# Optimization experiments

Hardware: AMD Instinct MI355X
Metric: run time of the kernel (lower is better)

Reference implementation:

```python
import math
import jax
import jax.numpy as jnp
from jax import lax

D_MODEL = 1024
BATCH = 8
SEQ = 4096
DEPTH = 4

GRID_W = 64
CTX_LEN = 256
N_MIXERS = 2
HEAD_DIM = 64
RWKV_HEADS = D_MODEL // HEAD_DIM
DECAY_LORA = 64
AAA_LORA = 64
MV_LORA = 32
GATE_LORA = 160
N_MIX_COEF = 6
DIFF_HEADS = D_MODEL // (2 * HEAD_DIM)
D_FF = 4 * D_MODEL
Q_BLOCK = 128
ROPE_THETA = 10000.0
ROPE_PAIRS = HEAD_DIM // 4
NORM_EPS = 1e-6
SUBLN_EPS = 1e-5
GN_EPS = 64e-5
N_RWKV = (DEPTH + 1) // 2
N_DIFF = DEPTH // 2
N_VRES = N_RWKV - 1


def _rmsnorm(x, g, eps=NORM_EPS):
    xf = x.astype(jnp.float32)
    y = xf * lax.rsqrt(jnp.mean(jnp.square(xf), axis=-1, keepdims=True) + eps)
    return (y * g).astype(x.dtype)


def _modulate(h, shift, scale):
    return h * (1 + scale) + shift


def _sqrelu_mlp(h, w1, w2):
    return jnp.square(jax.nn.relu(h @ w1)) @ w2


def _rope_tables(L):
    rows = L // GRID_W
    row = jnp.repeat(jnp.arange(rows, dtype=jnp.int32), GRID_W)
    col = jnp.tile(jnp.arange(GRID_W, dtype=jnp.int32), rows)
    inv = ROPE_THETA ** (-jnp.arange(ROPE_PAIRS, dtype=jnp.float32) / ROPE_PAIRS)
    ang_r = row.astype(jnp.float32)[:, None] * inv[None, :]
    ang_c = col.astype(jnp.float32)[:, None] * inv[None, :]
    return (jnp.cos(ang_r), jnp.sin(ang_r), jnp.cos(ang_c), jnp.sin(ang_c))


def _rope_half(x, cos, sin):
    x1, x2 = jnp.split(x, 2, axis=-1)
    return jnp.concatenate([x1 * cos - x2 * sin, x1 * sin + x2 * cos], axis=-1)


def _rope2d(x, rope):
    cos_r, sin_r, cos_c, sin_c = rope
    xr, xc = jnp.split(x, 2, axis=-1)
    return jnp.concatenate([_rope_half(xr, cos_r, sin_r), _rope_half(xc, cos_c, sin_c)], axis=-1).astype(x.dtype)


def _token_shift(h):
    z = jnp.zeros_like(h[:, :1])
    prev = jnp.concatenate([z, h[:, :-1]], axis=1)
    nxt = jnp.concatenate([h[:, 1:], z], axis=1)
    return 0.5 * (prev + nxt) - h


def _rwkv_features(h, mix, w_rkv, w0, w1, w2, a0, a1, a2, g1, g2, k_k, k_a, vres):
    B, T, _ = h.shape
    xx = _token_shift(h)
    xr, xw, xk, xv, xa, xg = (h + xx * mix[m] for m in range(N_MIX_COEF))
    r, k, v = jnp.einsum('sbtd,sde->sbte', jnp.stack([xr, xk, xv]), w_rkv)
    decays = tuple(
        jnp.exp(-jnp.exp(-jax.nn.softplus(-(w0[d] + jnp.tanh(xw @ w1[d]) @ w2[d]).astype(jnp.float32)) - 0.5))
        for d in range(2))
    gates = tuple(jax.nn.sigmoid(xg @ g1[d]) @ g2[d] for d in range(2))
    a = jax.nn.sigmoid(a0 + (xa @ a1) @ a2)
    if vres is not None:
        v_first, v0, v1, v2 = vres
        v = v + (v_first - v) * jax.nn.sigmoid(v0 + (xv @ v1) @ v2)
    kk = (k * k_k).reshape(B, T, RWKV_HEADS, HEAD_DIM)
    inv_norm = lax.rsqrt(jnp.maximum(jnp.sum(jnp.square(kk.astype(jnp.float32)), -1, keepdims=True), 1e-24))
    kk = (kk * inv_norm.astype(kk.dtype)).reshape(B, T, D_MODEL)
    k = k * (1 + (a - 1) * k_a)
    return (r, k, v, kk, a, decays, gates)


def _wkv_scan(r, decay, k, v, a_vec, b_vec, s0, reverse):
    B, T, _ = r.shape

    def to_steps(t):
        return jnp.moveaxis(t.astype(jnp.float32).reshape(B, T, RWKV_HEADS, HEAD_DIM), 1, 0)

    def step(S, inp):
        r_t, w_t, k_t, v_t, a_t, b_t = inp
        sa = jnp.einsum('bhvk,bhk->bhv', S, a_t)
        S = S * w_t[:, :, None, :] + sa[..., None] * b_t[:, :, None, :] + v_t[..., None] * k_t[:, :, None, :]
        return S, jnp.einsum('bhvk,bhk->bhv', S, r_t)

    s_fin, o = lax.scan(step, s0, tuple(to_steps(t) for t in (r, decay, k, v, a_vec, b_vec)), reverse=reverse)
    return s_fin, jnp.moveaxis(o, 0, 1).reshape(B, T, D_MODEL)


def _group_norm(o, g, b):
    B, T, _ = o.shape
    oh = o.astype(jnp.float32).reshape(B, T, RWKV_HEADS, HEAD_DIM)
    mu = jnp.mean(oh, axis=-1, keepdims=True)
    var = jnp.mean(jnp.square(oh - mu), axis=-1, keepdims=True)
    on = ((oh - mu) * lax.rsqrt(var + GN_EPS)).reshape(B, T, D_MODEL)
    return on * g + b


def _rwkv_output(f, o_f, o_b, r_k, ln_g, ln_b, w_o):
    r, k, v, _, _, _, gates = f
    B, T, _ = r.shape
    hs = (B, T, RWKV_HEADS, HEAD_DIM)
    bonus = (jnp.sum((r * k).reshape(hs) * r_k, axis=-1, keepdims=True) * v.reshape(hs)).reshape(B, T, D_MODEL)
    y_f = (_group_norm(o_f, ln_g, ln_b).astype(r.dtype) + bonus) * gates[0]
    y_b = (_group_norm(o_b, ln_g, ln_b).astype(r.dtype) + bonus) * gates[1]
    return (y_f + y_b) @ w_o


def _scan_dir(f, d, s_init, reverse):
    r, k, v, kk, a, decays, _ = f
    return _wkv_scan(r, decays[d], k, v, -kk, kk * a, s_init, reverse)


def _rwkv_mixer(h_lat, h_ctx, feat_params, out_params, vres_lat, vres_ctx, need_ctx_out):
    f_ctx = _rwkv_features(h_ctx, *feat_params, vres_ctx)
    f_lat = _rwkv_features(h_lat, *feat_params, vres_lat)
    s0 = jnp.zeros((h_lat.shape[0], RWKV_HEADS, HEAD_DIM, HEAD_DIM), jnp.float32)
    s_cf, o_cf = _scan_dir(f_ctx, 0, s0, False)
    _, o_lf = _scan_dir(f_lat, 0, s_cf, False)
    s_cb, o_cb = _scan_dir(f_ctx, 1, s0, True)
    _, o_lb = _scan_dir(f_lat, 1, s_cb, True)
    y_lat = _rwkv_output(f_lat, o_lf.astype(h_lat.dtype), o_lb.astype(h_lat.dtype), *out_params)
    y_ctx = _rwkv_output(f_ctx, o_cf.astype(h_ctx.dtype), o_cb.astype(h_ctx.dtype), *out_params) if need_ctx_out else None
    return y_lat, y_ctx, f_lat[2], f_ctx[2]


def _diff_attention(h_lat, h_ctx, w_qkv, w_o, lq1, lk1, lq2, lk2, subln_g, lambda_init, rope, need_ctx_out):
    B, L, _ = h_lat.shape

    def project(h):
        T = h.shape[1]
        q, k, v = jnp.split(h @ w_qkv, 3, axis=-1)
        q = q.reshape(B, T, DIFF_HEADS, 2, HEAD_DIM).transpose(0, 2, 3, 1, 4)
        k = k.reshape(B, T, DIFF_HEADS, 2, HEAD_DIM).transpose(0, 2, 3, 1, 4)
        v = v.reshape(B, T, DIFF_HEADS, 2 * HEAD_DIM).transpose(0, 2, 1, 3)
        return q, k, v

    q_l, k_l, v_l = project(h_lat)
    _, k_c, v_c = project(h_ctx) if not need_ctx_out else (None, None, None)
    if need_ctx_out:
        q_c, k_c, v_c = project(h_ctx)
    q_l = _rope2d(q_l, rope)
    k_l = _rope2d(k_l, rope)
    lam = (jnp.exp(jnp.sum(lq1 * lk1).astype(jnp.float32)) - jnp.exp(jnp.sum(lq2 * lk2).astype(jnp.float32))
           + lambda_init)
    scale = HEAD_DIM ** -0.5

    def combine(s):
        p = jax.nn.softmax(s.astype(jnp.float32) * scale, axis=-1)
        return p[:, :, 0] - lam * p[:, :, 1]

    def head_out(o):
        T = o.shape[1]
        o = _rmsnorm(o, subln_g, SUBLN_EPS) * (1 - lambda_init)
        return o.reshape(B, T, D_MODEL) @ w_o

    k_all = jnp.concatenate([k_l, k_c], axis=3)
    v_all = jnp.concatenate([v_l, v_c], axis=2)
    nb = L // Q_BLOCK
    q_blocks = q_l.reshape(B, DIFF_HEADS, 2, nb, Q_BLOCK, HEAD_DIM).transpose(3, 0, 1, 2, 4, 5)

    def block(qb):
        a = combine(jnp.einsum('bhsqd,bhskd->bhsqk', qb, k_all))
        return jnp.einsum('bhqk,bhkv->bhqv', a.astype(v_all.dtype), v_all)

    o_l = lax.map(block, q_blocks)
    o_l = o_l.transpose(1, 0, 3, 2, 4).reshape(B, L, DIFF_HEADS, 2 * HEAD_DIM)
    y_lat = head_out(o_l)
    y_ctx = None
    if need_ctx_out:
        a_c = combine(jnp.einsum('bhsqd,bhskd->bhsqk', q_c, k_c))
        o_c = jnp.einsum('bhqk,bhkv->bhqv', a_c.astype(v_c.dtype), v_c).transpose(0, 2, 1, 3)
        y_ctx = head_out(o_c)
    return y_lat, y_ctx


def setup_inputs(seed: int = 0) -> dict:
    key = jax.random.key(seed)
    ks = iter(jax.random.split(key, 48))
    D = D_MODEL

    def nrm(shape, s):
        return jax.random.normal(next(ks), shape, jnp.float32) * s

    def uni(shape, lo, hi):
        return jax.random.uniform(next(ks), shape, jnp.float32, lo, hi)

    return {
        'x': nrm((BATCH, SEQ, D), 1.0),
        'c': nrm((BATCH, D), 1.0),
        'ctx': nrm((BATCH, CTX_LEN, D), 1.0),
        'c_ctx': nrm((D,), 1.0),
        'ada_w': nrm((DEPTH, D, 6 * D), 0.5 * D ** -0.5),
        'ada_b': nrm((DEPTH, 6 * D), 0.01),
        'norm_g': 1.0 + nrm((DEPTH, 2, D), 0.02),
        'final_g': 1.0 + nrm((D,), 0.02),
        'rw_mix': uni((N_RWKV, N_MIX_COEF, D), 0.0, 1.0),
        'rw_w_rkv': nrm((N_RWKV, 3, D, D), D ** -0.5),
        'rw_w0': uni((N_RWKV, 2, D), -6.0, -1.0),
        'rw_w1': nrm((N_RWKV, 2, D, DECAY_LORA), D ** -0.5),
        'rw_w2': nrm((N_RWKV, 2, DECAY_LORA, D), 0.1 * DECAY_LORA ** -0.5),
        'rw_a0': nrm((N_RWKV, D), 0.1),
        'rw_a1': nrm((N_RWKV, D, AAA_LORA), D ** -0.5),
        'rw_a2': nrm((N_RWKV, AAA_LORA, D), 0.1 * AAA_LORA ** -0.5),
        'rw_g1': nrm((N_RWKV, 2, D, GATE_LORA), D ** -0.5),
        'rw_g2': nrm((N_RWKV, 2, GATE_LORA, D), GATE_LORA ** -0.5),
        'rw_kk': 0.85 + nrm((N_RWKV, D), 0.02),
        'rw_ka': 1.0 + nrm((N_RWKV, D), 0.02),
        'rw_rk': nrm((N_RWKV, RWKV_HEADS, HEAD_DIM), 0.1),
        'rw_ln_g': 1.0 + nrm((N_RWKV, D), 0.02),
        'rw_ln_b': nrm((N_RWKV, D), 0.01),
        'rw_w_o': nrm((N_RWKV, D, D), D ** -0.5),
        'rw_v0': 1.0 + nrm((N_VRES, D), 0.02),
        'rw_v1': nrm((N_VRES, D, MV_LORA), D ** -0.5),
        'rw_v2': nrm((N_VRES, MV_LORA, D), 0.1 * MV_LORA ** -0.5),
        'da_w_qkv': nrm((N_DIFF, D, 3 * D), D ** -0.5),
        'da_w_o': nrm((N_DIFF, D, D), D ** -0.5),
        'da_lq1': nrm((N_DIFF, HEAD_DIM), 0.1),
        'da_lk1': nrm((N_DIFF, HEAD_DIM), 0.1),
        'da_lq2': nrm((N_DIFF, HEAD_DIM), 0.1),
        'da_lk2': nrm((N_DIFF, HEAD_DIM), 0.1),
        'da_subln_g': 1.0 + nrm((N_DIFF, 2 * HEAD_DIM), 0.02),
        'mlp_w1': nrm((DEPTH, D, D_FF), D ** -0.5),
        'mlp_w2': nrm((DEPTH, D_FF, D), D_FF ** -0.5),
    }


def reference(x, c, ctx, c_ctx, ada_w, ada_b, norm_g, final_g,
              rw_mix, rw_w_rkv, rw_w0, rw_w1, rw_w2, rw_a0, rw_a1, rw_a2,
              rw_g1, rw_g2, rw_kk, rw_ka, rw_rk, rw_ln_g, rw_ln_b, rw_w_o,
              rw_v0, rw_v1, rw_v2,
              da_w_qkv, da_w_o, da_lq1, da_lk1, da_lq2, da_lk2, da_subln_g,
              mlp_w1, mlp_w2):
    L = x.shape[1]
    rope = _rope_tables(L)
    xc = ctx
    v_first_lat = None
    v_first_ctx = None
    for i in range(DEPTH):
        last = i == DEPTH - 1
        mod_lat = (jax.nn.silu(c) @ ada_w[i] + ada_b[i])[:, None, :]
        mod_ctx = jax.nn.silu(c_ctx) @ ada_w[i] + ada_b[i]
# ... rest of the reference not shown
```

## Files before the change

kernel.hip:

```cpp
#include <hip/hip_runtime.h>
#include <hip/hip_cooperative_groups.h>
#include <cstdio>
namespace cg = cooperative_groups;

#define DI __device__ __forceinline__
typedef unsigned short bf16_t;
using bf16x8 = __attribute__((ext_vector_type(8))) short;
using f32x16 = __attribute__((ext_vector_type(16))) float;
typedef __bf16 bfv2 __attribute__((ext_vector_type(2)));
typedef float fv2 __attribute__((ext_vector_type(2)));
#define MFMA32(a, b, c) __builtin_amdgcn_mfma_f32_32x32x16_bf16((a), (b), (c), 0, 0, 0)

constexpr int D = 1024, NB = 8, SL = 4096, CL = 256;
constexpr int NLAT = NB * SL, NCTX = NB * CL, NTOK = NLAT + NCTX;
constexpr int HROWS = NTOK / 2;
constexpr int TK = SL + CL;
constexpr size_t MiB = 1048576;
constexpr size_t OFF_W = 0, OFF_XC = 36 * MiB, OFF_MODS = 44 * MiB, OFF_MISC = 45 * MiB, OFF_VF = 46 * MiB, OFF_TR = 114 * MiB;
constexpr size_t W_RKV = 0;
constexpr size_t W_L1 = W_RKV + 3072ull * 2048;
constexpr size_t W_W2 = W_L1 + 640ull * 2048;
constexpr size_t W_A2 = W_W2 + 2ull * 65536;
constexpr size_t W_G2 = W_A2 + 65536;
constexpr size_t W_V2 = W_G2 + 2ull * 196608;
constexpr size_t W_WO = W_V2 + 65536;
constexpr size_t W_M1 = W_WO + 1048576;
constexpr size_t W_M2 = W_M1 + 4194304;
constexpr size_t W_QKV = 0;
constexpr size_t HALF_ARR = (size_t)HROWS * 1024 * 2;
constexpr size_t TR_HX = 0;
constexpr size_t TR_T1 = 2 * HALF_ARR;
constexpr size_t TR_R = TR_T1 + (size_t)HROWS * 640 * 2;
// ... 21 lines not shown
DI float sigmoidf_(float x) { return 1.f / (1.f + __expf(-x)); }
DI float wave_sum(float v) {
#pragma unroll
  for (int o = 32; o > 0; o >>= 1) v += __shfl_xor(v, o);
  return v;
}
template <int N> DI float ror_add(float x) { return x + __builtin_bit_cast(float, __builtin_amdgcn_mov_dpp(__builtin_bit_cast(int, x), 0x120 + N, 0xf, 0xf, true)); }
DI float rowsum16(float x) { x = ror_add<8>(x); x = ror_add<4>(x); x = ror_add<2>(x); x = ror_add<1>(x); return x; }

DI int opaque_tid() { int t = threadIdx.x; asm volatile("" : "+v"(t)); return t; }
DI float* resid_row(const P& p, int gr) { return gr < NLAT ? p.out + (size_t)gr * D : (float*)(p.ws + OFF_XC) + (size_t)(gr - NLAT) * D; }
DI int mod_row(int gr) { return gr < NLAT ? gr / SL : 8; }
DI const float* mods_ptr(const P& p, int layer, int mrow) { return (const float*)(p.ws + OFF_MODS) + ((size_t)layer * 9 + mrow) * 6144; }
DI int half_gtile(int hf, int lt) { return lt < 128 ? hf * 128 + lt : 256 + hf * 8 + (lt - 128); }
DI int first_tile(int base) { int g = gridDim.x; int s = (int)blockIdx.x - (base % g); if (s < 0) s += g; return s; }
DI float lambda_init(int layer) { return 0.8f - 0.6f * expf(-0.3f * (float)layer); }

DI void phase_init(const P& p, char* smem) {
  const int tidx = opaque_tid();
  const int tid = tidx;
  float* sc = (float*)smem;
  float* mods = (float*)(p.ws + OFF_MODS);
  for (int item = blockIdx.x; item < 96; item += gridDim.x) {
    const int layer = item / 24, cb = item % 24;
    __syncthreads();
    for (int i = tid; i < 9 * 1024; i += 256) {
      int r = i >> 10, k = i & 1023;
      float v = r < 8 ? p.c[r * 1024 + k] : p.c_ctx[k];
      sc[i] = v / (1.f + expf(-v));
    }
// ... 36 lines not shown
    misc[4096 + tid] = 0.f;
    if (tid < 2) {
      float s1 = 0.f, s2 = 0.f;
      for (int k = 0; k < 64; k++) { s1 += p.da_lq1[tid * 64 + k] * p.da_lk1[tid * 64 + k]; s2 += p.da_lq2[tid * 64 + k] * p.da_lk2[tid * 64 + k]; }
      misc[2048 + tid] = expf(s1) - expf(s2) + lambda_init(2 * tid + 1);
    }
  }
  const size_t n4 = (size_t)NLAT * D / 4, c4 = (size_t)NCTX * D / 4;
  const float4* xs = (const float4*)p.x; float4* xo = (float4*)p.out;
  for (size_t i = (size_t)blockIdx.x * 256 + tid; i < n4; i += (size_t)gridDim.x * 256) xo[i] = xs[i];
  const float4* cs = (const float4*)p.ctx; float4* co = (float4*)(p.ws + OFF_XC);
  for (size_t i = (size_t)blockIdx.x * 256 + tid; i < c4; i += (size_t)gridDim.x * 256) co[i] = cs[i];
}

DI void conv_mat(const float* __restrict__ src, int K, int N, bf16_t* __restrict__ dst, int ldd, int koff, const float* __restrict__ scale,
                 int Kp, int Np, float* sm, int& base) {
  const int tidx = opaque_tid();
  const int tid = tidx;
  const int tk = Kp / 64, tn = Np / 64, nt = tk * tn;
  for (int t = first_tile(base); t < nt; t += gridDim.x) {
    const int k0 = (t / tn) * 64, n0 = (t % tn) * 64;
    __syncthreads();
#pragma unroll
    for (int i = 0; i < 4; i++) {
      int kr = (tid >> 4) + 16 * i, nc = (tid & 15) * 4;
      float4 v = make_float4(0.f, 0.f, 0.f, 0.f);
      if (src != nullptr && k0 + kr < K && n0 + nc < N) {
        v = *(const float4*)(src + (size_t)(k0 + kr) * N + n0 + nc);
        if (scale) { float s = scale[k0 + kr]; v.x *= s; v.y *= s; v.z *= s; v.w *= s; }
      }
      sm[kr * 65 + nc + 0] = v.x; sm[kr * 65 + nc + 1] = v.y; sm[kr * 65 + nc + 2] = v.z; sm[kr * 65 + nc + 3] = v.w;
    }
    __syncthreads();
    const int n = tid >> 2, kb = (tid & 3) * 16;
    unsigned o[8];
#pragma unroll
    for (int i = 0; i < 8; i++) o[i] = pack2(sm[(kb + 2 * i) * 65 + n], sm[(kb + 2 * i + 1) * 65 + n]);
    uint4* dp = (uint4*)(dst + (size_t)(n0 + n) * ldd + koff + k0 + kb);
    dp[0] = make_uint4(o[0], o[1], o[2], o[3]);
    dp[1] = make_uint4(o[4], o[5], o[6], o[7]);
  }
  base += nt;
}

DI void phase_conv(const P& p, int layer, char* smem) {
  float* sm = (float*)smem;
  bf16_t* W = (bf16_t*)(p.ws + OFF_W);
  int base = 0;
  const int j = layer / 2;
  if ((layer & 1) == 0) {
    const int mixsel[3] = {0, 2, 3};
    for (int s = 0; s < 3; s++) {
      const float* src = p.rw_w_rkv + ((size_t)j * 3 + s) * 1048576;
      conv_mat(src, 1024, 1024, W + W_RKV + (size_t)s * 1024 * 2048, 2048, 0, nullptr, 1024, 1024, sm, base);
      conv_mat(src, 1024, 1024, W + W_RKV + (size_t)s * 1024 * 2048, 2048, 1024, p.rw_mix + ((size_t)j * 6 + mixsel[s]) * 1024, 1024, 1024, sm, base);
    }
    for (int pass = 0; pass < 2; pass++) {
      const int ko = pass * 1024;
      const float* m1 = pass ? p.rw_mix + ((size_t)j * 6 + 1) * 1024 : nullptr;
      const float* m4 = pass ? p.rw_mix + ((size_t)j * 6 + 4) * 1024 : nullptr;
      const float* m5 = pass ? p.rw_mix + ((size_t)j * 6 + 5) * 1024 : nullptr;
      const float* m3 = pass ? p.rw_mix + ((size_t)j * 6 + 3) * 1024 : nullptr;
      bf16_t* L1 = W + W_L1;
      conv_mat(p.rw_w1 + ((size_t)j * 2 + 0) * 65536, 1024, 64, L1 + 0ull * 2048, 2048, ko, m1, 1024, 64, sm, base);
      conv_mat(p.rw_w1 + ((size_t)j * 2 + 1) * 65536, 1024, 64, L1 + 64ull * 2048, 2048, ko, m1, 1024, 64, sm, base);
      conv_mat(p.rw_a1 + (size_t)j * 65536, 1024, 64, L1 + 128ull * 2048, 2048, ko, m4, 1024, 64, sm, base);
      conv_mat(p.rw_g1 + ((size_t)j * 2 + 0) * 163840, 1024, 160, L1 + 192ull * 2048, 2048, ko, m5, 1024, 192, sm, base);
      conv_mat(p.rw_g1 + ((size_t)j * 2 + 1) * 163840, 1024, 160, L1 + 384ull * 2048, 2048, ko, m5, 1024, 192, sm, base);
      conv_mat(j > 0 ? p.rw_v1 + (size_t)(j - 1) * 32768 : nullptr, 1024, 32, L1 + 576ull * 2048, 2048, ko, m3, 1024, 64, sm, base);
    }
    conv_mat(p.rw_w2 + ((size_t)j * 2 + 0) * 65536, 64, 1024, W + W_W2, 64, 0, nullptr, 64, 1024, sm, base);
    conv_mat(p.rw_w2 + ((size_t)j * 2 + 1) * 65536, 64, 1024, W + W_W2 + 65536, 64, 0, nullptr, 64, 1024, sm, base);
    conv_mat(p.rw_a2 + (size_t)j * 65536, 64, 1024, W + W_A2, 64, 0, nullptr, 64, 1024, sm, base);
    conv_mat(p.rw_g2 + ((size_t)j * 2 + 0) * 163840, 160, 1024, W + W_G2, 192, 0, nullptr, 192, 1024, sm, base);
    conv_mat(p.rw_g2 + ((size_t)j * 2 + 1) * 163840, 160, 1024, W + W_G2 + 196608, 192, 0, nullptr, 192, 1024, sm, base);
    conv_mat(j > 0 ? p.rw_v2 + (size_t)(j - 1) * 32768 : nullptr, 32, 1024, W + W_V2, 64, 0, nullptr, 64, 1024, sm, base);
    conv_mat(p.rw_w_o + (size_t)j * 1048576, 1024, 1024, W + W_WO, 1024, 0, nullptr, 1024, 1024, sm, base);
  } else {
    conv_mat(p.da_w_qkv + (size_t)j * 3145728, 1024, 3072, W + W_QKV, 1024, 0, nullptr, 1024, 3072, sm, base);
    conv_mat(p.da_w_o + (size_t)j * 1048576, 1024, 1024, W + W_WO, 1024, 0, nullptr, 1024, 1024, sm, base);
  }
  conv_mat(p.mlp_w1 + (size_t)layer * 4194304, 1024, 4096, W + W_M1, 1024, 0, nullptr, 1024, 4096, sm, base);
  conv_mat(p.mlp_w2 + (size_t)layer * 4194304, 4096, 1024, W + W_M2, 4096, 0, nullptr, 4096, 1024, sm, base);
}

DI void phase_prep(const P& p, int layer, int sub, int hf, bool shift, bf16_t* H, int ldh, bool skip_ctx) {
  const int tidx = opaque_tid();
  const int lane = tidx & 63, wv = tidx >> 6;
  const int nrows = hf < 0 ? (skip_ctx ? NLAT : NTOK) : HROWS;
  const int nseg = nrows / 8;
  const float* ng = p.norm_g + ((size_t)layer * 2 + sub) * 1024;
  for (int seg = blockIdx.x * 4 + wv; seg < nseg; seg += gridDim.x * 4) {
    const int lr0 = seg * 8;
    const int gr0 = hf < 0 ? lr0 : (lr0 < 16384 ? hf * 16384 + lr0 : NLAT + hf * 1024 + (lr0 - 16384));
    const bool lat = gr0 < NLAT;
    const int T = lat ? SL : CL;
    const int t0 = lat ? (gr0 % SL) : ((gr0 - NLAT) % CL);
    const float* xbase = resid_row(p, gr0);
// ... 102 lines not shown
      bf16x8 af[2], bq[2];
#pragma unroll
      for (int mi = 0; mi < 2; mi++) af[mi] = *(const bf16x8*)(a_s + mi * 32 * LDT + kk * 16);
#pragma unroll
      for (int ni = 0; ni < 2; ni++) bq[ni] = *(const bf16x8*)(b_s + ni * 32 * LDT + kk * 16);
#pragma unroll
      for (int mi = 0; mi < 2; mi++)
#pragma unroll
        for (int ni = 0; ni < 2; ni++) acc[mi][ni] = MFMA32(af[mi], bq[ni], acc[mi][ni]);
    }
    __builtin_amdgcn_sched_barrier(0);
    if (kt + 1 < nk) G_STORE(sA + (cur ^ 1) * 128 * LDT, sB + (cur ^ 1) * 128 * LDT);
    __syncthreads();
  }
}
constexpr int EST = 132;
DI void acc_to_lds(const f32x16 (&acc)[2][2], float* es) {
  const int tidx = opaque_tid();
  const int lane = tidx & 63, w = tidx >> 6, wm = w >> 1, wn = w & 1;
#pragma unroll
  for (int mi = 0; mi < 2; mi++)
#pragma unroll
    for (int ni = 0; ni < 2; ni++)
#pragma unroll
      for (int r = 0; r < 16; r++)
        es[(wm * 64 + mi * 32 + (r & 3) + 8 * (r >> 2) + 4 * (lane >> 5)) * EST + wn * 64 + ni * 32 + (lane & 31)] = acc[mi][ni][r];
}
#define EPI8_BEGIN                                                                   \
  {                                                                                  \
    float* es = (float*)smem;                                                        \
// ... 25 lines not shown
  const int r = t % G, round = t / G;
  const int xcd = r & 7, li = r >> 3;
  const int smn = Mt >> 3, snn = Nt / tn;
  const int st = round * 8 + xcd;
  if (st >= smn * snn) return false;
  const int smi = st % smn, sni = st / smn;
  mt = smi * 8 + (li & 7);
  nt = sni * tn + (li >> 3);
  return true;
}
DI int xcd_rounds(int Mt, int Nt) { const int tn = gridDim.x >> 6; return ((Mt >> 3) * (Nt / tn) + 7) >> 3; }

DI void phase_t1(const P& p, char* smem) {
  const int tidx = opaque_tid();
  const bf16_t* HX = (const bf16_t*)(p.ws + OFF_TR + TR_HX);
  const bf16_t* WL1 = (const bf16_t*)(p.ws + OFF_W) + W_L1;
  bf16_t* T1 = (bf16_t*)(p.ws + OFF_TR + TR_T1);
  for (int t = blockIdx.x; t < 136 * 5; t += gridDim.x) {
    const int nt = t % 5, lt = t / 5;
    f32x16 acc[2][2];
    gemm_mainloop(HX + (size_t)lt * 128 * 2048, 2048, WL1 + (size_t)nt * 128 * 2048, 2048, 2048, smem, acc);
    EPI8_BEGIN
      const int c = nt * 128 + col;
      if (c < 128) {
#pragma unroll
        for (int e = 0; e < 8; e++) v[e] = tanhf(v[e]);
      } else if (c >= 192 && c < 576) {
#pragma unroll
        for (int e = 0; e < 8; e++) v[e] = sigmoidf_(v[e]);
      }
      *(uint4*)(T1 + (size_t)(lt * 128 + row) * 640 + c) = pack8(v);
    EPI8_END
  }
}

DI void phase_feat(const P& p, int layer, int hf, char* smem) {
  const int tidx = opaque_tid();
  const int j = layer / 2;
  const bf16_t* W = (const bf16_t*)(p.ws + OFF_W);
  const bf16_t* HX = (const bf16_t*)(p.ws + OFF_TR + TR_HX);
  const bf16_t* T1 = (const bf16_t*)(p.ws + OFF_TR + TR_T1);
  bf16_t* VF = (bf16_t*)(p.ws + OFF_VF);
  for (int t = blockIdx.x; t < xcd_rounds(136, 24) * (int)gridDim.x; t += gridDim.x) {
    int lt, nt;
    if (!xcd_tile(t, 136, 24, lt, nt)) continue;
    const int s = nt / 8, n0 = (nt % 8) * 128;
    const int gt = half_gtile(hf, lt);
    f32x16 acc[2][2];
    bf16_t* outp = (bf16_t*)(p.ws + OFF_TR + (s == 0 ? TR_R : (s == 1 ? TR_K : TR_V)));
    if (s == 2 && j > 0) {
      gemm_mainloop(T1 + (size_t)lt * 128 * 640 + 576, 640, W + W_V2 + (size_t)n0 * 64, 64, 64, smem, acc);
      const float* v0 = p.rw_v0 + (size_t)(j - 1) * 1024;
      EPI8_BEGIN
        const int c = n0 + col;
#pragma unroll
        for (int e = 0; e < 8; e++) v[e] = sigmoidf_(v0[c + e] + v[e]);
        *(uint4*)(outp + (size_t)(lt * 128 + row) * 1024 + c) = pack8(v);
      EPI8_END
    }
    gemm_mainloop(HX + (size_t)lt * 128 * 2048, 2048, W + W_RKV + ((size_t)s * 1024 + n0) * 2048, 2048, 2048, smem, acc);
    if (s < 2) {
      EPI8_BEGIN
        *(uint4*)(outp + (size_t)(lt * 128 + row) * 1024 + n0 + col) = pack8(v);
      EPI8_END
    } else if (j == 0) {
      EPI8_BEGIN
        const uint4 u = pack8(v);
        *(uint4*)(outp + (size_t)(lt * 128 + row) * 1024 + n0 + col) = u;
        *(uint4*)(VF + (size_t)(gt * 128 + row) * 1024 + n0 + col) = u;
      EPI8_END
    } else {
      EPI8_BEGIN
        const size_t oi = (size_t)(lt * 128 + row) * 1024 + n0 + col;
        float sg[8], vf[8];
        unpack8(*(const uint4*)(outp + oi), sg);
// ... 211 lines not shown
    for (int e = 0; e < 8; e++) {
      const int w = e >> 1;
      const float v = (e & 1) ? hi_bf(av[w]) : lo_bf(av[w]);
      const float g0 = (e & 1) ? hi_bf(ag0[w]) : lo_bf(ag0[w]);
      const float g1 = (e & 1) ? hi_bf(ag1[w]) : lo_bf(ag1[w]);
      const float bonus = br * v;
      y[e] = ((of[e] - muf) * rsf * lg[e] + lb[e] + bonus) * g0 + ((obv[e] - mub) * rsb * lg[e] + lb[e] + bonus) * g1;
    }
    *(uint4*)(G0 + off) = make_uint4(pack2(y[0], y[1]), pack2(y[2], y[3]), pack2(y[4], y[5]), pack2(y[6], y[7]));
  }
}

DI void phase_rw_out(const P& p, int layer, int hf, char* smem) {
  const int tidx = opaque_tid();
  const bf16_t* Y = (const bf16_t*)(p.ws + OFF_TR + TR_G0);
  const bf16_t* WO = (const bf16_t*)(p.ws + OFF_W) + W_WO;
  const int nlt = (layer == 3) ? 128 : 136;
  for (int t = blockIdx.x; t < xcd_rounds(nlt, 8) * (int)gridDim.x; t += gridDim.x) {
    int lt, nt_;
    if (!xcd_tile(t, nlt, 8, lt, nt_)) continue;
    const int n0 = nt_ * 128;
    const int gt = half_gtile(hf, lt);
    f32x16 acc[2][2];
    gemm_mainloop(Y + (size_t)lt * 128 * 1024, 1024, WO + (size_t)n0 * 1024, 1024, 1024, smem, acc);
    const float* gate = mods_ptr(p, layer, mod_row(gt * 128)) + 2048 + n0;
    float* xr = resid_row(p, gt * 128) + n0;
    EPI8_BEGIN
      resid_update(xr + (size_t)row * D + col, gate + col, v);
    EPI8_END
  }
}

DI void phase_mlp1(const P& p, int layer, char* smem) {
  const int tidx = opaque_tid();
  const bf16_t* H2 = (const bf16_t*)(p.ws + OFF_TR + TR_H2);
  const bf16_t* W1 = (const bf16_t*)(p.ws + OFF_W) + W_M1;
  bf16_t* HID = (bf16_t*)(p.ws + OFF_TR + TR_HID);
  const int nmt = (layer == 3) ? 256 : 272;
  const int ngrp = nmt / 16;
  (void)ngrp;
  for (int t = blockIdx.x; t < xcd_rounds(nmt, 32) * (int)gridDim.x; t += gridDim.x) {
    int gt, nt;
    if (!xcd_tile(t, nmt, 32, gt, nt)) continue;
    f32x16 acc[2][2];
    gemm_mainloop(H2 + (size_t)gt * 128 * 1024, 1024, W1 + (size_t)nt * 128 * 1024, 1024, 1024, smem, acc);
    EPI8_BEGIN
#pragma unroll
      for (int e = 0; e < 8; e++) { const float rl = fmaxf(v[e], 0.f); v[e] = rl * rl; }
      *(uint4*)(HID + (size_t)(gt * 128 + row) * 4096 + nt * 128 + col) = pack8(v);
    EPI8_END
  }
}
DI void phase_mlp2(const P& p, int layer, char* smem) {
  const int tidx = opaque_tid();
  const bf16_t* HID = (const bf16_t*)(p.ws + OFF_TR + TR_HID);
  const bf16_t* W2 = (const bf16_t*)(p.ws + OFF_W) + W_M2;
  const int nmt = (layer == 3) ? 256 : 272;
  for (int t = blockIdx.x; t < xcd_rounds(nmt, 8) * (int)gridDim.x; t += gridDim.x) {
    int gt, nt_;
    if (!xcd_tile(t, nmt, 8, gt, nt_)) continue;
    const int n0 = nt_ * 128;
    f32x16 acc[2][2];
    gemm_mainloop(HID + (size_t)gt * 128 * 4096, 4096, W2 + (size_t)n0 * 4096, 4096, 4096, smem, acc);
    const float* gate = mods_ptr(p, layer, mod_row(gt * 128)) + 5120 + n0;
    float* xr = resid_row(p, gt * 128) + n0;
    EPI8_BEGIN
      resid_update(xr + (size_t)row * D + col, gate + col, v);
    EPI8_END
  }
}

DI void phase_qkv(const P& p, int layer, char* smem) {
  const int tidx = opaque_tid();
  const bf16_t* H = (const bf16_t*)(p.ws + OFF_TR + TR_H);
  const bf16_t* WQ = (const bf16_t*)(p.ws + OFF_W) + W_QKV;
  bf16_t* Q = (bf16_t*)(p.ws + OFF_TR + TR_Q);
  bf16_t* Kb = (bf16_t*)(p.ws + OFF_TR + TR_KK);
  bf16_t* VT = (bf16_t*)(p.ws + OFF_TR + TR_VT);
  const float* cosT = (const float*)(p.ws + OFF_MISC);
  const float* sinT = cosT + 1024;
  for (int t = blockIdx.x; t < xcd_rounds(272, 24) * (int)gridDim.x; t += gridDim.x) {
    int gt, nt;
    if (!xcd_tile(t, 272, 24, gt, nt)) continue;
    f32x16 acc[2][2];
    gemm_mainloop(H + (size_t)gt * 128 * 1024, 1024, WQ + (size_t)nt * 128 * 1024, 1024, 1024, smem, acc);
    const bool lat = gt < 256;
    const int b = lat ? gt / 32 : (gt - 256) / 2;
    const int t0 = lat ? (gt % 32) * 128 : (gt - 256) % 2 * 128;
    const int tq0 = lat ? t0 : SL + t0;
    const int typ = nt / 8, h = nt % 8;
// ... 114 lines not shown
      f32x16 o[4];
#pragma unroll
      for (int db = 0; db < 4; db++)
#pragma unroll
        for (int r = 0; r < 16; r++) o[db][r] = 0.f;
      float l = 0.f;
      uint4 rk0, rk1, rv0, rv1, rv2, rv3;
      const unsigned kvo = (unsigned)((tid >> 3) * 64 + (tid & 7) * 8);
      const unsigned vvo = (unsigned)((tid >> 3) * TK + (tid & 7) * 8);
      const unsigned sko = (unsigned)((tid >> 3) * LDT + (tid & 7) * 8);
      const unsigned svo = (unsigned)((tid >> 3) * LDV + (tid & 7) * 8);
#define ISSUE_KV(kt_)                                                             \
      {                                                                           \
        const bf16_t* kb_ = Kp0 + (size_t)(kbeg + (kt_) * 64) * 64;               \
        const bf16_t* vb_ = Vp0 + (kbeg + (kt_) * 64);                            \
        rk0 = *(const uint4*)(kb_ + kvo);                                         \
        rk1 = *(const uint4*)(kb_ + (kvo + 32u * 64u));                           \
        rv0 = *(const uint4*)(vb_ + vvo);                                         \
        rv1 = *(const uint4*)(vb_ + (vvo + 32u * (unsigned)TK));                  \
        rv2 = *(const uint4*)(vb_ + (vvo + 64u * (unsigned)TK));                  \
        rv3 = *(const uint4*)(vb_ + (vvo + 96u * (unsigned)TK));                  \
      }
#define ST_V(ptr_, r_) { *(uint2*)(ptr_) = make_uint2(r_.x, r_.y); *(uint2*)((ptr_) + 4) = make_uint2(r_.z, r_.w); }
#define STAGE_KV(buf_)                                                            \
      {                                                                           \
        bf16_t* ks_ = sK + (buf_) * 64 * LDT + sko;                               \
        bf16_t* vs_ = sV + (buf_) * 128 * LDV + svo;                              \
        *(uint4*)(ks_) = rk0;                                                     \
        *(uint4*)(ks_ + 32 * LDT) = rk1;                                          \
        ST_V(vs_, rv0); ST_V(vs_ + 32 * LDV, rv1); ST_V(vs_ + 64 * LDV, rv2); ST_V(vs_ + 96 * LDV, rv3); \
      }
      __syncthreads();
      ISSUE_KV(0);
      STAGE_KV(0);
      __syncthreads();
      for (int kt = 0; kt < ntiles; kt++) {
// ... 75 lines not shown
#pragma unroll
          for (int rq = 0; rq < 4; rq++) {
            const int d = db * 32 + 8 * rq + 4 * g;
            const float4 sg = *(const float4*)(subg + d);
            *(uint2*)(op + d) = make_uint2(pack2(o[db][4 * rq] * rs * sg.x, o[db][4 * rq + 1] * rs * sg.y),
                                           pack2(o[db][4 * rq + 2] * rs * sg.z, o[db][4 * rq + 3] * rs * sg.w));
          }
      }
    }
  }
}

DI void phase_at_out(const P& p, int layer, char* smem) {
  const int tidx = opaque_tid();
  const bf16_t* O = (const bf16_t*)(p.ws + OFF_TR + TR_H);
  const bf16_t* WO = (const bf16_t*)(p.ws + OFF_W) + W_WO;
  const int nmt = (layer == 3) ? 256 : 272;
  for (int t = blockIdx.x; t < xcd_rounds(nmt, 8) * (int)gridDim.x; t += gridDim.x) {
    int gt, nt_;
    if (!xcd_tile(t, nmt, 8, gt, nt_)) continue;
    const int n0 = nt_ * 128;
    f32x16 acc[2][2];
    gemm_mainloop(O + (size_t)gt * 128 * 1024, 1024, WO + (size_t)n0 * 1024, 1024, 1024, smem, acc);
    const float* gate = mods_ptr(p, layer, mod_row(gt * 128)) + 2048 + n0;
    float* xr = resid_row(p, gt * 128) + n0;
    EPI8_BEGIN
      resid_update(xr + (size_t)row * D + col, gate + col, v);
    EPI8_END
  }
}

// ... 134 lines not shown
  }
#ifndef DUP
#define DUP 0
#endif
#define STEPD(id, body)                              \
  {                                                  \
    if (only < 0 || only == step) {                  \
      P q;                                           \
      load_params(q, s_tbl);                         \
      body;                                          \
      if (DUP == id) { __syncthreads(); body; }      \
    }                                                \
    step++;                                          \
    if (only < 0) GSYNC();                           \
  }
  STEP(phase_init(q, smem));
  for (int layer = 0; layer < 4; layer++) {
    STEPD(1, phase_conv(q, layer, smem));
    if ((layer & 1) == 0) {
      for (int hf = 0; hf < 2; hf++) {
        STEP(phase_prep(q, layer, 0, hf, true, (bf16_t*)(q.ws + OFF_TR + TR_HX), 2048, false));
        STEPD(3, phase_t1(q, smem));
        STEPD(4, phase_feat(q, layer, hf, smem));
        STEPD(5, phase_scan(q, layer, smem));
        STEP(phase_combine(q, layer));
        STEP(phase_rw_out(q, layer, hf, smem));
      }
    } else {
      STEP(phase_prep(q, layer, 0, -1, false, (bf16_t*)(q.ws + OFF_TR + TR_H), 1024, false));
      STEPD(7, phase_qkv(q, layer, smem));
      STEPD(8, phase_attn(q, layer, smem));
      STEP(phase_at_out(q, layer, smem));
    }
    STEP(phase_prep(q, layer, 1, -1, false, (bf16_t*)(q.ws + OFF_TR + TR_H2), 1024, layer == 3));
    STEPD(9, phase_mlp1(q, layer, smem));
    STEP(phase_mlp2(q, layer, smem));
  }
  STEP(phase_final(q));
}

#ifndef MULTI_LAUNCH
#define MULTI_LAUNCH 0
#endif
constexpr int NSTEPS = 1 + 2 * (1 + 12 + 3) + 2 * (1 + 4 + 3) + 1;

extern "C" void kernel_launch(void* const* d_in, const int* in_sizes, int n_in, void* d_out, int out_size, void* d_ws, size_t ws_size,
                              hipStream_t stream) {
  static int grid_blocks = 0;
  if (!grid_blocks) {
    int dev = 0, cus = 0, per_cu = 0;
    hipGetDevice(&dev);
    hipDeviceGetAttribute(&cus, hipDeviceAttributeMultiprocessorCount, dev);
    hipOccupancyMaxActiveBlocksPerMultiprocessor(&per_cu, mega, 256, 0);
    if (per_cu < 1) per_cu = 1;
    if (per_cu > 2) per_cu = 2;
    grid_blocks = cus * per_cu;
  }
  P p{};
  const float** fp = (const float**)&p;
// ... 20 lines not shown
```

Baseline: 13.21 ms.

## Overlap weight conversion with other phases and apply token-shift mix inside GEMM load

Weight conversion no longer runs as a separate grid-synchronized step. Conversion for layer 0 is folded into the init step, and conversion for the next layer runs inside the scan step (using blocks beyond the first 256 when available) or inside the attention prep step. Even and odd layers now use separate weight buffers (a second region at a new workspace offset), so the next layer's weights can be written while the current layer is still running. This removes four global barriers and hides conversion behind phases that leave CUs idle. The RKV projection also stops storing pre-scaled mixed weight copies: the token-shift mix is applied on the fly while the activation tile is staged into LDS, which cuts conversion work but adds extra loads and ALU work to that GEMM. An asm barrier on the K/V load offsets in attention is a small scheduling tweak.

```diff
diff --git a/kernel.hip b/kernel.hip
--- a/kernel.hip
+++ b/kernel.hip
@@ -16,6 +16,7 @@
 constexpr int HROWS = NTOK / 2;
 constexpr int TK = SL + CL;
 constexpr size_t MiB = 1048576;
+constexpr size_t OFF_W2 = 476 * MiB;
 constexpr size_t OFF_W = 0, OFF_XC = 36 * MiB, OFF_MODS = 44 * MiB, OFF_MISC = 45 * MiB, OFF_VF = 46 * MiB, OFF_TR = 114 * MiB;
 constexpr size_t W_RKV = 0;
 constexpr size_t W_L1 = W_RKV + 3072ull * 2048;
@@ -67,6 +68,7 @@
 DI const float* mods_ptr(const P& p, int layer, int mrow) { return (const float*)(p.ws + OFF_MODS) + ((size_t)layer * 9 + mrow) * 6144; }
 DI int half_gtile(int hf, int lt) { return lt < 128 ? hf * 128 + lt : 256 + hf * 8 + (lt - 128); }
 DI int first_tile(int base) { int g = gridDim.x; int s = (int)blockIdx.x - (base % g); if (s < 0) s += g; return s; }
+DI size_t w_off(int layer) { return (layer & 1) ? OFF_W2 : OFF_W; }
 DI float lambda_init(int layer) { return 0.8f - 0.6f * expf(-0.3f * (float)layer); }
 
 DI void phase_init(const P& p, char* smem) {
@@ -133,11 +135,13 @@
 }
 
 DI void conv_mat(const float* __restrict__ src, int K, int N, bf16_t* __restrict__ dst, int ldd, int koff, const float* __restrict__ scale,
-                 int Kp, int Np, float* sm, int& base) {
+                 int Kp, int Np, float* sm, int& base, int vb, int vg) {
   const int tidx = opaque_tid();
   const int tid = tidx;
   const int tk = Kp / 64, tn = Np / 64, nt = tk * tn;
-  for (int t = first_tile(base); t < nt; t += gridDim.x) {
+  int t0_ = vb - (base % vg);
+  if (t0_ < 0) t0_ += vg;
+  for (int t = t0_; t < nt; t += vg) {
     const int k0 = (t / tn) * 64, n0 = (t % tn) * 64;
     __syncthreads();
 #pragma unroll
@@ -162,17 +166,16 @@
   base += nt;
 }
 
-DI void phase_conv(const P& p, int layer, char* smem) {
+DI void phase_conv(const P& p, int layer, char* smem, int vb, int vg) {
+  if (vb < 0) return;
   float* sm = (float*)smem;
-  bf16_t* W = (bf16_t*)(p.ws + OFF_W);
+  bf16_t* W = (bf16_t*)(p.ws + w_off(layer));
   int base = 0;
   const int j = layer / 2;
   if ((layer & 1) == 0) {
-    const int mixsel[3] = {0, 2, 3};
     for (int s = 0; s < 3; s++) {
       const float* src = p.rw_w_rkv + ((size_t)j * 3 + s) * 1048576;
-      conv_mat(src, 1024, 1024, W + W_RKV + (size_t)s * 1024 * 2048, 2048, 0, nullptr, 1024, 1024, sm, base);
-      conv_mat(src, 1024, 1024, W + W_RKV + (size_t)s * 1024 * 2048, 2048, 1024, p.rw_mix + ((size_t)j * 6 + mixsel[s]) * 1024, 1024, 1024, sm, base);
+      conv_mat(src, 1024, 1024, W + W_RKV + (size_t)s * 1024 * 2048, 2048, 0, nullptr, 1024, 1024, sm, base, vb, vg);
     }
     for (int pass = 0; pass < 2; pass++) {
       const int ko = pass * 1024;
@@ -181,26 +184,26 @@
       const float* m5 = pass ? p.rw_mix + ((size_t)j * 6 + 5) * 1024 : nullptr;
       const float* m3 = pass ? p.rw_mix + ((size_t)j * 6 + 3) * 1024 : nullptr;
       bf16_t* L1 = W + W_L1;
-      conv_mat(p.rw_w1 + ((size_t)j * 2 + 0) * 65536, 1024, 64, L1 + 0ull * 2048, 2048, ko, m1, 1024, 64, sm, base);
-      conv_mat(p.rw_w1 + ((size_t)j * 2 + 1) * 65536, 1024, 64, L1 + 64ull * 2048, 2048, ko, m1, 1024, 64, sm, base);
-      conv_mat(p.rw_a1 + (size_t)j * 65536, 1024, 64, L1 + 128ull * 2048, 2048, ko, m4, 1024, 64, sm, base);
-      conv_mat(p.rw_g1 + ((size_t)j * 2 + 0) * 163840, 1024, 160, L1 + 192ull * 2048, 2048, ko, m5, 1024, 192, sm, base);
-      conv_mat(p.rw_g1 + ((size_t)j * 2 + 1) * 163840, 1024, 160, L1 + 384ull * 2048, 2048, ko, m5, 1024, 192, sm, base);
-      conv_mat(j > 0 ? p.rw_v1 + (size_t)(j - 1) * 32768 : nullptr, 1024, 32, L1 + 576ull * 2048, 2048, ko, m3, 1024, 64, sm, base);
-    }
-    conv_mat(p.rw_w2 + ((size_t)j * 2 + 0) * 65536, 64, 1024, W + W_W2, 64, 0, nullptr, 64, 1024, sm, base);
-    conv_mat(p.rw_w2 + ((size_t)j * 2 + 1) * 65536, 64, 1024, W + W_W2 + 65536, 64, 0, nullptr, 64, 1024, sm, base);
-    conv_mat(p.rw_a2 + (size_t)j * 65536, 64, 1024, W + W_A2, 64, 0, nullptr, 64, 1024, sm, base);
-    conv_mat(p.rw_g2 + ((size_t)j * 2 + 0) * 163840, 160, 1024, W + W_G2, 192, 0, nullptr, 192, 1024, sm, base);
-    conv_mat(p.rw_g2 + ((size_t)j * 2 + 1) * 163840, 160, 1024, W + W_G2 + 196608, 192, 0, nullptr, 192, 1024, sm, base);
-    conv_mat(j > 0 ? p.rw_v2 + (size_t)(j - 1) * 32768 : nullptr, 32, 1024, W + W_V2, 64, 0, nullptr, 64, 1024, sm, base);
-    conv_mat(p.rw_w_o + (size_t)j * 1048576, 1024, 1024, W + W_WO, 1024, 0, nullptr, 1024, 1024, sm, base);
+      conv_mat(p.rw_w1 + ((size_t)j * 2 + 0) * 65536, 1024, 64, L1 + 0ull * 2048, 2048, ko, m1, 1024, 64, sm, base, vb, vg);
+      conv_mat(p.rw_w1 + ((size_t)j * 2 + 1) * 65536, 1024, 64, L1 + 64ull * 2048, 2048, ko, m1, 1024, 64, sm, base, vb, vg);
+      conv_mat(p.rw_a1 + (size_t)j * 65536, 1024, 64, L1 + 128ull * 2048, 2048, ko, m4, 1024, 64, sm, base, vb, vg);
+      conv_mat(p.rw_g1 + ((size_t)j * 2 + 0) * 163840, 1024, 160, L1 + 192ull * 2048, 2048, ko, m5, 1024, 192, sm, base, vb, vg);
+      conv_mat(p.rw_g1 + ((size_t)j * 2 + 1) * 163840, 1024, 160, L1 + 384ull * 2048, 2048, ko, m5, 1024, 192, sm, base, vb, vg);
+      conv_mat(j > 0 ? p.rw_v1 + (size_t)(j - 1) * 32768 : nullptr, 1024, 32, L1 + 576ull * 2048, 2048, ko, m3, 1024, 64, sm, base, vb, vg);
+    }
+    conv_mat(p.rw_w2 + ((size_t)j * 2 + 0) * 65536, 64, 1024, W + W_W2, 64, 0, nullptr, 64, 1024, sm, base, vb, vg);
+    conv_mat(p.rw_w2 + ((size_t)j * 2 + 1) * 65536, 64, 1024, W + W_W2 + 65536, 64, 0, nullptr, 64, 1024, sm, base, vb, vg);
+    conv_mat(p.rw_a2 + (size_t)j * 65536, 64, 1024, W + W_A2, 64, 0, nullptr, 64, 1024, sm, base, vb, vg);
+    conv_mat(p.rw_g2 + ((size_t)j * 2 + 0) * 163840, 160, 1024, W + W_G2, 192, 0, nullptr, 192, 1024, sm, base, vb, vg);
+    conv_mat(p.rw_g2 + ((size_t)j * 2 + 1) * 163840, 160, 1024, W + W_G2 + 196608, 192, 0, nullptr, 192, 1024, sm, base, vb, vg);
+    conv_mat(j > 0 ? p.rw_v2 + (size_t)(j - 1) * 32768 : nullptr, 32, 1024, W + W_V2, 64, 0, nullptr, 64, 1024, sm, base, vb, vg);
+    conv_mat(p.rw_w_o + (size_t)j * 1048576, 1024, 1024, W + W_WO, 1024, 0, nullptr, 1024, 1024, sm, base, vb, vg);
   } else {
-    conv_mat(p.da_w_qkv + (size_t)j * 3145728, 1024, 3072, W + W_QKV, 1024, 0, nullptr, 1024, 3072, sm, base);
-    conv_mat(p.da_w_o + (size_t)j * 1048576, 1024, 1024, W + W_WO, 1024, 0, nullptr, 1024, 1024, sm, base);
-  }
-  conv_mat(p.mlp_w1 + (size_t)layer * 4194304, 1024, 4096, W + W_M1, 1024, 0, nullptr, 1024, 4096, sm, base);
-  conv_mat(p.mlp_w2 + (size_t)layer * 4194304, 4096, 1024, W + W_M2, 4096, 0, nullptr, 4096, 1024, sm, base);
+    conv_mat(p.da_w_qkv + (size_t)j * 3145728, 1024, 3072, W + W_QKV, 1024, 0, nullptr, 1024, 3072, sm, base, vb, vg);
+    conv_mat(p.da_w_o + (size_t)j * 1048576, 1024, 1024, W + W_WO, 1024, 0, nullptr, 1024, 1024, sm, base, vb, vg);
+  }
+  conv_mat(p.mlp_w1 + (size_t)layer * 4194304, 1024, 4096, W + W_M1, 1024, 0, nullptr, 1024, 4096, sm, base, vb, vg);
+  conv_mat(p.mlp_w2 + (size_t)layer * 4194304, 4096, 1024, W + W_M2, 4096, 0, nullptr, 4096, 1024, sm, base, vb, vg);
 }
 
 DI void phase_prep(const P& p, int layer, int sub, int hf, bool shift, bf16_t* H, int ldh, bool skip_ctx) {
@@ -333,6 +336,79 @@
     __syncthreads();
   }
 }
+DI uint4 mix8(const uint4 h, const uint4 x, const float4 m0, const float4 m1) {
+  uint4 o;
+  o.x = pack2(lo_bf(h.x) + lo_bf(x.x) * m0.x, hi_bf(h.x) + hi_bf(x.x) * m0.y);
+  o.y = pack2(lo_bf(h.y) + lo_bf(x.y) * m0.z, hi_bf(h.y) + hi_bf(x.y) * m0.w);
+  o.z = pack2(lo_bf(h.z) + lo_bf(x.z) * m1.x, hi_bf(h.z) + hi_bf(x.z) * m1.y);
+  o.w = pack2(lo_bf(h.w) + lo_bf(x.w) * m1.z, hi_bf(h.w) + hi_bf(x.w) * m1.w);
+  return o;
+}
+DI void gemm_mainloop_mix(const bf16_t* __restrict__ HX, const float* __restrict__ mix, const bf16_t* __restrict__ Bt, int ldb, char* smem, f32x16 (&acc)[2][2]) {
+  const int tidx = opaque_tid();
+  bf16_t* sA = (bf16_t*)smem;
+  bf16_t* sB = sA + 2 * 128 * LDT;
+  const int tid = tidx, lane = tid & 63, w = tid >> 6, wm = w >> 1, wn = w & 1;
+  const int lrow = tid >> 3, lkc = (tid & 7) * 8;
+#pragma unroll
+  for (int mi = 0; mi < 2; mi++)
+#pragma unroll
+    for (int ni = 0; ni < 2; ni++)
+#pragma unroll
+      for (int r = 0; r < 16; r++) acc[mi][ni][r] = 0.f;
+  const unsigned ao = (unsigned)(lrow * 2048 + lkc), bo = (unsigned)(lrow * ldb + lkc);
+  const unsigned a32 = 32u * 2048u, b32 = (unsigned)(32 * ldb);
+  uint4 h0, h1, h2, h3, x0, x1, x2, x3, rb0, rb1, rb2, rb3;
+  float4 m0, m1;
+#define GM_LOAD(kstep_)                                                                                  \
+  {                                                                                                      \
+    const bf16_t* Ab_ = HX + (kstep_) * 64;                                                              \
+    const bf16_t* Bb_ = Bt + (kstep_) * 64;                                                              \
+    h0 = *(const uint4*)(Ab_ + ao); h1 = *(const uint4*)(Ab_ + (ao + a32));                              \
+    h2 = *(const uint4*)(Ab_ + (ao + 2 * a32)); h3 = *(const uint4*)(Ab_ + (ao + 3 * a32));              \
+    x0 = *(const uint4*)(Ab_ + (ao + 1024u)); x1 = *(const uint4*)(Ab_ + (ao + a32 + 1024u));            \
+    x2 = *(const uint4*)(Ab_ + (ao + 2 * a32 + 1024u)); x3 = *(const uint4*)(Ab_ + (ao + 3 * a32 + 1024u)); \
+    rb0 = *(const uint4*)(Bb_ + bo); rb1 = *(const uint4*)(Bb_ + (bo + b32));                            \
+    rb2 = *(const uint4*)(Bb_ + (bo + 2 * b32)); rb3 = *(const uint4*)(Bb_ + (bo + 3 * b32));            \
+    m0 = *(const float4*)(mix + (kstep_) * 64 + lkc); m1 = *(const float4*)(mix + (kstep_) * 64 + lkc + 4); \
+  }
+#define GM_STORE(buf_)                                                                                   \
+  {                                                                                                      \
+    bf16_t* a_w = sA + (buf_) * 128 * LDT + lrow * LDT + lkc;                                            \
+    bf16_t* b_w = sB + (buf_) * 128 * LDT + lrow * LDT + lkc;                                            \
+    *(uint4*)(a_w) = mix8(h0, x0, m0, m1); *(uint4*)(a_w + 32 * LDT) = mix8(h1, x1, m0, m1);             \
+    *(uint4*)(a_w + 64 * LDT) = mix8(h2, x2, m0, m1); *(uint4*)(a_w + 96 * LDT) = mix8(h3, x3, m0, m1);  \
+    *(uint4*)(b_w) = rb0; *(uint4*)(b_w + 32 * LDT) = rb1; *(uint4*)(b_w + 64 * LDT) = rb2; *(uint4*)(b_w + 96 * LDT) = rb3; \
+  }
+  GM_LOAD(0);
+  GM_STORE(0);
+  __syncthreads();
+  const int aoff = (wm * 64 + (lane & 31)) * LDT + (lane >> 5) * 8;
+  const int boff = (wn * 64 + (lane & 31)) * LDT + (lane >> 5) * 8;
+  for (int kt = 0; kt < 16; kt++) {
+    const int cur = kt & 1;
+    if (kt + 1 < 16) GM_LOAD(kt + 1);
+    __builtin_amdgcn_sched_barrier(0);
+    const bf16_t* a_s = sA + cur * 128 * LDT + aoff;
+    const bf16_t* b_s = sB + cur * 128 * LDT + boff;
+#pragma unroll
+    for (int kk = 0; kk < 4; kk++) {
+      bf16x8 af[2], bq[2];
+#pragma unroll
+      for (int mi = 0; mi < 2; mi++) af[mi] = *(const bf16x8*)(a_s + mi * 32 * LDT + kk * 16);
+#pragma unroll
+      for (int ni = 0; ni < 2; ni++) bq[ni] = *(const bf16x8*)(b_s + ni * 32 * LDT + kk * 16);
+#pragma unroll
+      for (int mi = 0; mi < 2; mi++)
+#pragma unroll
+        for (int ni = 0; ni < 2; ni++) acc[mi][ni] = MFMA32(af[mi], bq[ni], acc[mi][ni]);
+    }
+    __builtin_amdgcn_sched_barrier(0);
+    if (kt + 1 < 16) GM_STORE(cur ^ 1);
+    __syncthreads();
+  }
+}
+
 constexpr int EST = 132;
 DI void acc_to_lds(const f32x16 (&acc)[2][2], float* es) {
   const int tidx = opaque_tid();
@@ -388,7 +464,7 @@
 DI void phase_t1(const P& p, char* smem) {
   const int tidx = opaque_tid();
   const bf16_t* HX = (const bf16_t*)(p.ws + OFF_TR + TR_HX);
-  const bf16_t* WL1 = (const bf16_t*)(p.ws + OFF_W) + W_L1;
+  const bf16_t* WL1 = (const bf16_t*)(p.ws + w_off(0)) + W_L1;
   bf16_t* T1 = (bf16_t*)(p.ws + OFF_TR + TR_T1);
   for (int t = blockIdx.x; t < 136 * 5; t += gridDim.x) {
     const int nt = t % 5, lt = t / 5;
@@ -411,7 +487,7 @@
 DI void phase_feat(const P& p, int layer, int hf, char* smem) {
   const int tidx = opaque_tid();
   const int j = layer / 2;
-  const bf16_t* W = (const bf16_t*)(p.ws + OFF_W);
+  const bf16_t* W = (const bf16_t*)(p.ws + w_off(layer));
   const bf16_t* HX = (const bf16_t*)(p.ws + OFF_TR + TR_HX);
   const bf16_t* T1 = (const bf16_t*)(p.ws + OFF_TR + TR_T1);
   bf16_t* VF = (bf16_t*)(p.ws + OFF_VF);
@@ -432,7 +508,10 @@
         *(uint4*)(outp + (size_t)(lt * 128 + row) * 1024 + c) = pack8(v);
       EPI8_END
     }
-    gemm_mainloop(HX + (size_t)lt * 128 * 2048, 2048, W + W_RKV + ((size_t)s * 1024 + n0) * 2048, 2048, 2048, smem, acc);
+    {
+      const int mixsel = s == 0 ? 0 : (s == 1 ? 2 : 3);
+      gemm_mainloop_mix(HX + (size_t)lt * 128 * 2048, p.rw_mix + ((size_t)j * 6 + mixsel) * 1024, W + W_RKV + ((size_t)s * 1024 + n0) * 2048, 2048, smem, acc);
+    }
     if (s < 2) {
       EPI8_BEGIN
         *(uint4*)(outp + (size_t)(lt * 128 + row) * 1024 + n0 + col) = pack8(v);
@@ -674,7 +753,7 @@
 DI void phase_rw_out(const P& p, int layer, int hf, char* smem) {
   const int tidx = opaque_tid();
   const bf16_t* Y = (const bf16_t*)(p.ws + OFF_TR + TR_G0);
-  const bf16_t* WO = (const bf16_t*)(p.ws + OFF_W) + W_WO;
+  const bf16_t* WO = (const bf16_t*)(p.ws + w_off(layer)) + W_WO;
   const int nlt = (layer == 3) ? 128 : 136;
   for (int t = blockIdx.x; t < xcd_rounds(nlt, 8) * (int)gridDim.x; t += gridDim.x) {
     int lt, nt_;
@@ -694,7 +773,7 @@
 DI void phase_mlp1(const P& p, int layer, char* smem) {
   const int tidx = opaque_tid();
   const bf16_t* H2 = (const bf16_t*)(p.ws + OFF_TR + TR_H2);
-  const bf16_t* W1 = (const bf16_t*)(p.ws + OFF_W) + W_M1;
+  const bf16_t* W1 = (const bf16_t*)(p.ws + w_off(layer)) + W_M1;
   bf16_t* HID = (bf16_t*)(p.ws + OFF_TR + TR_HID);
   const int nmt = (layer == 3) ? 256 : 272;
   const int ngrp = nmt / 16;
@@ -714,7 +793,7 @@
 DI void phase_mlp2(const P& p, int layer, char* smem) {
   const int tidx = opaque_tid();
   const bf16_t* HID = (const bf16_t*)(p.ws + OFF_TR + TR_HID);
-  const bf16_t* W2 = (const bf16_t*)(p.ws + OFF_W) + W_M2;
+  const bf16_t* W2 = (const bf16_t*)(p.ws + w_off(layer)) + W_M2;
   const int nmt = (layer == 3) ? 256 : 272;
   for (int t = blockIdx.x; t < xcd_rounds(nmt, 8) * (int)gridDim.x; t += gridDim.x) {
     int gt, nt_;
@@ -733,7 +812,7 @@
 DI void phase_qkv(const P& p, int layer, char* smem) {
   const int tidx = opaque_tid();
   const bf16_t* H = (const bf16_t*)(p.ws + OFF_TR + TR_H);
-  const bf16_t* WQ = (const bf16_t*)(p.ws + OFF_W) + W_QKV;
+  const bf16_t* WQ = (const bf16_t*)(p.ws + w_off(layer)) + W_QKV;
   bf16_t* Q = (bf16_t*)(p.ws + OFF_TR + TR_Q);
   bf16_t* Kb = (bf16_t*)(p.ws + OFF_TR + TR_KK);
   bf16_t* VT = (bf16_t*)(p.ws + OFF_TR + TR_VT);
@@ -878,12 +957,14 @@
       {                                                                           \
         const bf16_t* kb_ = Kp0 + (size_t)(kbeg + (kt_) * 64) * 64;               \
         const bf16_t* vb_ = Vp0 + (kbeg + (kt_) * 64);                            \
-        rk0 = *(const uint4*)(kb_ + kvo);                                         \
-        rk1 = *(const uint4*)(kb_ + (kvo + 32u * 64u));                           \
-        rv0 = *(const uint4*)(vb_ + vvo);                                         \
-        rv1 = *(const uint4*)(vb_ + (vvo + 32u * (unsigned)TK));                  \
-        rv2 = *(const uint4*)(vb_ + (vvo + 64u * (unsigned)TK));                  \
-        rv3 = *(const uint4*)(vb_ + (vvo + 96u * (unsigned)TK));                  \
+        unsigned kvo_ = kvo, vvo_ = vvo;                                          \
+        asm volatile("" : "+v"(kvo_), "+v"(vvo_));     \
+        rk0 = *(const uint4*)(kb_ + kvo_);                                        \
+        rk1 = *(const uint4*)(kb_ + (kvo_ + 32u * 64u));                          \
+        rv0 = *(const uint4*)(vb_ + vvo_);                                        \
+        rv1 = *(const uint4*)(vb_ + (vvo_ + 32u * (unsigned)TK));                 \
+        rv2 = *(const uint4*)(vb_ + (vvo_ + 64u * (unsigned)TK));                 \
+        rv3 = *(const uint4*)(vb_ + (vvo_ + 96u * (unsigned)TK));                 \
       }
 #define ST_V(ptr_, r_) { *(uint2*)(ptr_) = make_uint2(r_.x, r_.y); *(uint2*)((ptr_) + 4) = make_uint2(r_.z, r_.w); }
 #define STAGE_KV(buf_)                                                            \
@@ -989,7 +1070,7 @@
 DI void phase_at_out(const P& p, int layer, char* smem) {
   const int tidx = opaque_tid();
   const bf16_t* O = (const bf16_t*)(p.ws + OFF_TR + TR_H);
-  const bf16_t* WO = (const bf16_t*)(p.ws + OFF_W) + W_WO;
+  const bf16_t* WO = (const bf16_t*)(p.ws + w_off(layer)) + W_WO;
   const int nmt = (layer == 3) ? 256 : 272;
   for (int t = blockIdx.x; t < xcd_rounds(nmt, 8) * (int)gridDim.x; t += gridDim.x) {
     int gt, nt_;
@@ -1154,20 +1235,21 @@
     step++;                                          \
     if (only < 0) GSYNC();                           \
   }
-  STEP(phase_init(q, smem));
+  STEP(phase_init(q, smem); __syncthreads(); phase_conv(q, 0, smem, blockIdx.x, gridDim.x));
   for (int layer = 0; layer < 4; layer++) {
-    STEPD(1, phase_conv(q, layer, smem));
     if ((layer & 1) == 0) {
       for (int hf = 0; hf < 2; hf++) {
         STEP(phase_prep(q, layer, 0, hf, true, (bf16_t*)(q.ws + OFF_TR + TR_HX), 2048, false));
         STEPD(3, phase_t1(q, smem));
         STEPD(4, phase_feat(q, layer, hf, smem));
-        STEPD(5, phase_scan(q, layer, smem));
+        STEPD(5, phase_scan(q, layer, smem);
+              if (hf == 0) { __syncthreads(); phase_conv(q, layer + 1, smem, gridDim.x > 256 ? (int)blockIdx.x - 256 : (int)blockIdx.x, gridDim.x > 256 ? (int)gridDim.x - 256 : (int)gridDim.x); });
         STEP(phase_combine(q, layer));
         STEP(phase_rw_out(q, layer, hf, smem));
       }
     } else {
-      STEP(phase_prep(q, layer, 0, -1, false, (bf16_t*)(q.ws + OFF_TR + TR_H), 1024, false));
+      STEP(phase_prep(q, layer, 0, -1, false, (bf16_t*)(q.ws + OFF_TR + TR_H), 1024, false);
+           if (layer + 1 < 4) { __syncthreads(); phase_conv(q, layer + 1, smem, blockIdx.x, gridDim.x); });
       STEPD(7, phase_qkv(q, layer, smem));
       STEPD(8, phase_attn(q, layer, smem));
       STEP(phase_at_out(q, layer, smem));
@@ -1182,7 +1264,7 @@
 #ifndef MULTI_LAUNCH
 #define MULTI_LAUNCH 0
 #endif
-constexpr int NSTEPS = 1 + 2 * (1 + 12 + 3) + 2 * (1 + 4 + 3) + 1;
+constexpr int NSTEPS = 1 + 2 * (12 + 3) + 2 * (4 + 3) + 1;
 
 extern "C" void kernel_launch(void* const* d_in, const int* in_sizes, int n_in, void* d_out, int out_size, void* d_ws, size_t ws_size,
                               hipStream_t stream) {
```

Result: faster. 12.82 ms (-3.0%).
